# Performance work log

Measured on AMD Instinct MI355X. Metric: run time of the kernel, lower is better.

Reference implementation:

```python
"""Hybrid residual block for a chunk-causal streaming encoder (Hymba-style parallel head groups).

Each layer: h = RMSNorm(x); one combined input projection produces, for two parallel head groups,
  - multi-scale pooling mixer (PoolFormer style): value path (POOL_WIDTH) + SiLU gate path (POOL_WIDTH)
  - chunked attention with clipped relative-position bias (U2 / streaming Conformer style):
    q, k, v (ATTN_WIDTH each) + SiLU gate path (ATTN_WIDTH)
Branch outputs are gated, concatenated over head groups, passed through one output projection
and added to the residual stream. A final RMSNorm is applied after the stack.

Inputs:  x (BATCH, SEQ, D_MODEL) float32 plus per-layer parameters (leading DEPTH axis).
Output:  (BATCH, SEQ, D_MODEL).
"""
import math
import jax, jax.numpy as jnp
from jax import lax

D_MODEL = 1024
BATCH = 8
SEQ = 8192
DEPTH = 1

CHUNK = 64
MIX_WIDTH = D_MODEL
POOL_WIDTH = MIX_WIDTH // 2
ATTN_WIDTH = MIX_WIDTH - POOL_WIDTH
POOL_WINDOWS = (2, 4, 8, 16)
N_POOL_GROUPS = len(POOL_WINDOWS)
POOL_GROUP_DIM = POOL_WIDTH // N_POOL_GROUPS
HEAD_DIM = 64
N_HEADS = ATTN_WIDTH // HEAD_DIM
LEFT_CHUNKS = 8
BAND = (LEFT_CHUNKS + 1) * CHUNK
MAX_REL = 64
N_REL = 2 * MAX_REL + 1
IN_PROJ_WIDTH = 2 * POOL_WIDTH + 4 * ATTN_WIDTH
EPS = 1e-6
MASK_VALUE = -1e30


def rms_norm(x, g):
    xf = x.astype(jnp.float32)
    y = xf * lax.rsqrt(jnp.mean(xf * xf, axis=-1, keepdims=True) + EPS)
    return (y * g.astype(jnp.float32)).astype(x.dtype)


def multiscale_pool(v, pool_w, pool_scale):
    """Causal multi-scale pooling mixer. v: (B, S, POOL_WIDTH) -> (B, S, POOL_WIDTH)."""
    S = v.shape[1]
    vf = v.astype(jnp.float32)
    cs = jnp.pad(jnp.cumsum(vf, axis=1), ((0, 0), (1, 0), (0, 0)))
    t = jnp.arange(S)
    diffs = []
    for gi, w in enumerate(POOL_WINDOWS):
        sl = slice(gi * POOL_GROUP_DIM, (gi + 1) * POOL_GROUP_DIM)
        cs_g = cs[..., sl]
        lo = jnp.maximum(t + 1 - w, 0)
        win_sum = cs_g[:, 1:] - jnp.take(cs_g, lo, axis=1)
        count = (t + 1 - lo).astype(jnp.float32)[None, :, None]
        diffs.append(win_sum / count - vf[..., sl])
    d = jnp.stack(diffs, axis=2)
    y = jnp.einsum('bsgc,gcd->bsgd', d, pool_w.astype(jnp.float32))
    y = y.reshape(y.shape[0], S, POOL_WIDTH) * pool_scale.astype(jnp.float32)
    return y.astype(v.dtype)


def chunked_rel_attention(q, k, v, rel_bias):
    """Chunk-causal banded attention. q,k,v: (B, S, H, Dh); each chunk reads itself + LEFT_CHUNKS previous chunks."""
    B, S, H, Dh = q.shape
    n_chunks = S // CHUNK
    pad = LEFT_CHUNKS * CHUNK
    kp = jnp.pad(k, ((0, 0), (pad, 0), (0, 0), (0, 0)))
    vp = jnp.pad(v, ((0, 0), (pad, 0), (0, 0), (0, 0)))
    qc = jnp.moveaxis(q.reshape(B, n_chunks, CHUNK, H, Dh), 1, 0)
    i = jnp.arange(CHUNK)
    j = jnp.arange(BAND)
    rel = j[None, :] - pad - i[:, None]
    rel_idx = jnp.clip(rel, -MAX_REL, MAX_REL) + MAX_REL
    bias = rel_bias.astype(jnp.float32)[:, rel_idx]
    scale = 1.0 / math.sqrt(Dh)

    def one_chunk(args):
        c, qb = args
        start = c * CHUNK
        kb = lax.dynamic_slice_in_dim(kp, start, BAND, axis=1)
        vb = lax.dynamic_slice_in_dim(vp, start, BAND, axis=1)
        s = jnp.einsum('bqhd,bkhd->bhqk', qb, kb).astype(jnp.float32) * scale + bias[None]
        valid = (start + j - pad) >= 0
        s = jnp.where(valid[None, None, None, :], s, MASK_VALUE)
        p = jax.nn.softmax(s, axis=-1)
        return jnp.einsum('bhqk,bkhd->bqhd', p.astype(vb.dtype), vb)

    out = lax.map(one_chunk, (jnp.arange(n_chunks), qc))
    return jnp.moveaxis(out, 0, 1).reshape(B, S, H * Dh)


def setup_inputs(seed: int = 0) -> dict:
    key = jax.random.key(seed)
    ks = jax.random.split(key, 9)
    x = jax.random.normal(ks[0], (BATCH, SEQ, D_MODEL), jnp.float32)
    norm_gain = 1.0 + 0.02 * jax.random.normal(ks[1], (DEPTH, D_MODEL), jnp.float32)
    w_in = jax.random.normal(ks[2], (DEPTH, D_MODEL, IN_PROJ_WIDTH), jnp.float32) * D_MODEL ** -0.5
    pool_w = jax.random.normal(ks[3], (DEPTH, N_POOL_GROUPS, POOL_GROUP_DIM, POOL_GROUP_DIM), jnp.float32) * POOL_GROUP_DIM ** -0.5
    pool_scale = 1.0 + 0.02 * jax.random.normal(ks[4], (DEPTH, POOL_WIDTH), jnp.float32)
    rel_bias = 0.5 * jax.random.normal(ks[5], (DEPTH, N_HEADS, N_REL), jnp.float32)
    w_out = jax.random.normal(ks[6], (DEPTH, MIX_WIDTH, D_MODEL), jnp.float32) * MIX_WIDTH ** -0.5
    final_norm_gain = 1.0 + 0.02 * jax.random.normal(ks[7], (D_MODEL,), jnp.float32)
    return {"x": x, "norm_gain": norm_gain, "w_in": w_in, "pool_w": pool_w,
            "pool_scale": pool_scale, "rel_bias": rel_bias, "w_out": w_out,
            "final_norm_gain": final_norm_gain}


def reference(x, norm_gain, w_in, pool_w, pool_scale, rel_bias, w_out, final_norm_gain):
    B, S, _ = x.shape
    for layer in range(DEPTH):
        h = rms_norm(x, norm_gain[layer])
        proj = jnp.einsum('bsd,de->bse', h, w_in[layer])
        o = 0
        pool_v = proj[..., o:o + POOL_WIDTH]; o += POOL_WIDTH
        pool_g = proj[..., o:o + POOL_WIDTH]; o += POOL_WIDTH
        q = proj[..., o:o + ATTN_WIDTH]; o += ATTN_WIDTH
        k = proj[..., o:o + ATTN_WIDTH]; o += ATTN_WIDTH
        v = proj[..., o:o + ATTN_WIDTH]; o += ATTN_WIDTH
        attn_g = proj[..., o:o + ATTN_WIDTH]
        y_pool = multiscale_pool(pool_v, pool_w[layer], pool_scale[layer]) * jax.nn.silu(pool_g)
        qh = q.reshape(B, S, N_HEADS, HEAD_DIM)
        kh = k.reshape(B, S, N_HEADS, HEAD_DIM)
        vh = v.reshape(B, S, N_HEADS, HEAD_DIM)
        y_attn = chunked_rel_attention(qh, kh, vh, rel_bias[layer]) * jax.nn.silu(attn_g)
        y = jnp.concatenate([y_pool, y_attn], axis=-1)
        x = x + jnp.einsum('bse,ed->bsd', y, w_out[layer])
    return rms_norm(x, final_norm_gain)
```

## Files before the change

kernel.hip:

```cpp
#include <hip/hip_runtime.h>
#include <hip/hip_cooperative_groups.h>
#include <cstdio>
#include <cstdint>
namespace pg8 {
#define PG8_LAS __attribute__((address_space(3)))
typedef unsigned short bf16_t;
typedef short bf16x8 __attribute__((ext_vector_type(8)));
typedef float f32x4 __attribute__((ext_vector_type(4)));
typedef unsigned u32x4 __attribute__((ext_vector_type(4)));
constexpr int BM = 256, BK = 64, HALF = 128, HTB = HALF * BK * 2  , STAGE_BYTES = 8 * HTB, NXCD = 8, WGM = 8;

__host__ __device__ __forceinline__ int lds_byte(int r, int c) { const int st = (r >> 4) * 2 + (c >> 5), rr = r & 15, cc = c & 31, ob = rr * 64 + cc * 2; return st * 1024 + (ob ^ (((ob >> 9) & 1) << 5)); }
__host__ __device__ __forceinline__ void stage_rc(int b, int& R, int& C) { const int st = b / 1024, sb = b % 1024, swz = sb ^ (((sb >> 9) & 1) << 5); R = (st >> 1) * 16 + swz / 64; C = (st & 1) * 32 + (swz % 64) / 2; }
__host__ __device__ __forceinline__ int perm32(int rho) { const int n = rho >> 4, i = rho & 15; return 8 * (i >> 2) + 4 * n + (i & 3); }

struct Unit { int pm, pn; };
struct Gemm { const bf16_t* A; const bf16_t* Bt; int M, N, K; };

struct StaticOrder {
    int nM, nN, nwg, G, c;
    __host__ __device__ void init(int M, int N, int G_, int c_) { nM = M / BM; nN = N / BM; nwg = nM * nN; G = G_; c = c_; }
    __host__ __device__ bool next(int i, Unit& u) const {
        const long L = (long)i * G + c; if (L >= nwg) return false;
        int wgid = (int)L; { const int q = nwg / NXCD, r = nwg % NXCD, xcd = wgid % NXCD, off = wgid / NXCD; wgid = (xcd < r ? xcd * (q + 1) : r * (q + 1) + (xcd - r) * q) + off; }
        const int nig = WGM * nN, gid = wgid / nig, fm = gid * WGM, gsz = (nM - fm) < WGM ? (nM - fm) : WGM;
        u.pm = fm + ((wgid % nig) % gsz); u.pn = (wgid % nig) / gsz; return true;
    }
    __device__ __forceinline__ void a_ready(const Unit&) const {}
    __device__ __forceinline__ void done(const Unit&) const {}
};

__device__ __forceinline__ unsigned cvt_pk_bf16(float lo, float hi) { unsigned r; asm volatile("v_cvt_pk_bf16_f32 %0, %1, %2" : "=v"(r) : "v"(lo), "v"(hi)); return r; }
__device__ __forceinline__ unsigned short bf16_1(float v) { return (unsigned short)(cvt_pk_bf16(v, v) & 0xffffu); }
struct EpiProj {
    static constexpr bool PERM = true, AFTER_DRAIN = false;
    bf16_t* P; bf16_t* KF; bf16_t* VF;
    __device__ __forceinline__ void operator()(const f32x4 (&acc)[2][2][4][2], const Unit& u, int wr, int wc, int fr, int fq) const {
        const int row0 = u.pm * BM + wr * 64 + fr, col0 = u.pn * BM + wc * 32 + 8 * fq;
        if (u.pn == 6 || u.pn == 7) {
            const int b = row0 >> 13, s0 = row0 & 8191;
#pragma unroll
            for (int ai = 0; ai < 2; ++ai)
#pragma unroll
                for (int m = 0; m < 4; ++m) { const int s = s0 + ai * HALF + m * 16;
#pragma unroll
                    for (int bj = 0; bj < 2; ++bj) { const int ck = col0 - 1536 + bj * HALF, h = ck >> 6, d0 = ck & 63;
                        const size_t idx = ((((((size_t)(b * 8 + h) * 256 + (s >> 5)) * 4 + (d0 >> 4)) * 2 + ((d0 >> 3) & 1)) * 32 + (s & 31))) * 8;
                        const f32x4 v0 = acc[ai][bj][m][0], v1 = acc[ai][bj][m][1];
                        u32x4 w; w.x = cvt_pk_bf16(v0[0], v0[1]); w.y = cvt_pk_bf16(v0[2], v0[3]); w.z = cvt_pk_bf16(v1[0], v1[1]); w.w = cvt_pk_bf16(v1[2], v1[3]);
                        *(u32x4*)(KF + idx) = w; } }
        } else if (u.pn == 8 || u.pn == 9) {
            const int b = row0 >> 13, s0 = row0 & 8191;
#pragma unroll
            for (int ai = 0; ai < 2; ++ai)
#pragma unroll
                for (int m = 0; m < 4; ++m) { const int s = s0 + ai * HALF + m * 16;
                    const int sj = ((s >> 3) & 1) * 4 + (s & 3), shi = (s >> 2) & 1, ss2 = (s >> 4) & 1, sblk = s >> 5;
#pragma unroll
                    for (int bj = 0; bj < 2; ++bj) { const int cv = col0 - 2048 + bj * HALF, h = cv >> 6, d0 = cv & 63;
                        bf16_t* base = VF + (((((((size_t)(b * 8 + h) * 256 + sblk) * 2 + ss2) * 2 + (d0 >> 5)) * 2 + shi) * 32 + (d0 & 31))) * 8 + sj;
#pragma unroll
                        for (int n = 0; n < 2; ++n)
#pragma unroll
                            for (int e = 0; e < 4; ++e) base[(4 * n + e) * 8] = bf16_1(acc[ai][bj][m][n][e]); } }
        } else {
#pragma unroll
            for (int ai = 0; ai < 2; ++ai)
#pragma unroll
                for (int m = 0; m < 4; ++m) { bf16_t* rowp = P + (size_t)(row0 + ai * HALF + m * 16) * 3072 + col0;
#pragma unroll
                    for (int bj = 0; bj < 2; ++bj) { const f32x4 v0 = acc[ai][bj][m][0], v1 = acc[ai][bj][m][1];
                        u32x4 w; w.x = cvt_pk_bf16(v0[0], v0[1]); w.y = cvt_pk_bf16(v0[2], v0[3]); w.z = cvt_pk_bf16(v1[0], v1[1]); w.w = cvt_pk_bf16(v1[2], v1[3]);
                        *(u32x4*)(rowp + bj * HALF) = w; } }
        }
    }
};
struct EpiOut {
    static constexpr bool PERM = false, AFTER_DRAIN = false;
    const float* X; float* O; unsigned* part; unsigned* cnt; const float* gain;
    __device__ __forceinline__ void operator()(f32x4 (&acc)[2][2][4][2], const Unit& u, int wr, int wc, int fr, int fq) const {
        const int row0 = u.pm * BM + wr * 64 + fr, col0 = u.pn * BM + wc * 32 + 4 * fq;
#pragma unroll
        for (int ai = 0; ai < 2; ++ai)
#pragma unroll
            for (int m = 0; m < 4; ++m) { const int row = row0 + ai * HALF + m * 16; const size_t off = (size_t)row * 1024 + col0; float ss = 0.f;
#pragma unroll
                for (int bj = 0; bj < 2; ++bj)
#pragma unroll
                    for (int n = 0; n < 2; ++n) { const f32x4 xv = *(const f32x4*)(X + off + bj * HALF + n * 16); const f32x4 o = xv + acc[ai][bj][m][n];
                        acc[ai][bj][m][n] = o; ss += (o[0] * o[0] + o[1] * o[1]) + (o[2] * o[2] + o[3] * o[3]); }
                ss += __shfl_xor(ss, 16); ss += __shfl_xor(ss, 32);
                if (fq == 0) __hip_atomic_store(part + (size_t)row * 16 + u.pn * 4 + wc, __builtin_bit_cast(unsigned, ss), __ATOMIC_RELAXED, __HIP_MEMORY_SCOPE_AGENT); }
        asm volatile("s_waitcnt vmcnt(0)" ::: "memory");
        unsigned* cw = cnt + 64 * u.pm;
        if ((threadIdx.x & 63) == 0) __hip_atomic_fetch_add(cw, 1u, __ATOMIC_RELAXED, __HIP_MEMORY_SCOPE_AGENT);
        { unsigned sp = 0;
          while ((unsigned)__builtin_amdgcn_readfirstlane(__hip_atomic_load(cw, __ATOMIC_RELAXED, __HIP_MEMORY_SCOPE_AGENT)) < 32u) { __builtin_amdgcn_s_sleep(1); if (++sp > (1u << 22)) break; } }
        asm volatile("" ::: "memory");
        f32x4 gv[2][2];
#pragma unroll
        for (int bj = 0; bj < 2; ++bj)
#pragma unroll
            for (int n = 0; n < 2; ++n) gv[bj][n] = *(const f32x4*)(gain + col0 + bj * HALF + n * 16);
        unsigned long long w0[8], w1[8];
#pragma unroll
        for (int t = 0; t < 8; ++t) { const int row = row0 + (t >> 2) * HALF + (t & 3) * 16;
            const unsigned long long* pp = (const unsigned long long*)(part + (size_t)row * 16 + 4 * fq);
            w0[t] = __hip_atomic_load(pp, __ATOMIC_RELAXED, __HIP_MEMORY_SCOPE_AGENT); w1[t] = __hip_atomic_load(pp + 1, __ATOMIC_RELAXED, __HIP_MEMORY_SCOPE_AGENT); }
        asm volatile("" ::: "memory");
#pragma unroll
        for (int ai = 0; ai < 2; ++ai)
#pragma unroll
            for (int m = 0; m < 4; ++m) { const int t = ai * 4 + m; const int row = row0 + ai * HALF + m * 16; const size_t off = (size_t)row * 1024 + col0;
                float tot = (__builtin_bit_cast(float, (unsigned)w0[t]) + __builtin_bit_cast(float, (unsigned)(w0[t] >> 32))) + (__builtin_bit_cast(float, (unsigned)w1[t]) + __builtin_bit_cast(float, (unsigned)(w1[t] >> 32)));
                tot += __shfl_xor(tot, 16); tot += __shfl_xor(tot, 32);
                const float rstd = 1.0f / sqrtf(tot * (1.f / 1024.f) + 1e-6f);
#pragma unroll
                for (int bj = 0; bj < 2; ++bj)
#pragma unroll
                    for (int n = 0; n < 2; ++n) __builtin_nontemporal_store(acc[ai][bj][m][n] * rstd * gv[bj][n], (f32x4*)(O + off + bj * HALF + n * 16)); }
    }
};
template <class Epi, class Sched, bool ALIGN_EPI = false, bool SP2 = false>
__device__ __forceinline__ void gemm_phase(PG8_LAS unsigned char* lds, const Gemm g, const Sched& S, const Epi& E) {
    int tid_ = threadIdx.x; asm volatile("" : "+v"(tid_));
    const int tid = tid_, wid = __builtin_amdgcn_readfirstlane(tid >> 6), lane = tid & 63, wr = wid >> 2, wc = wid & 3, fr = lane & 15, fq = lane >> 4;
    const int K = g.K, nt = K / BK;
    unsigned voffA[2], voffB[2];
#pragma unroll
    for (int i = 0; i < 2; ++i) { int R, C; stage_rc(tid * 16 + i * 8192, R, C); const int Rb = Epi::PERM ? ((R & ~31) + perm32(R & 31)) : R;
        voffA[i] = (unsigned)(R * K + C) * 2u; voffB[i] = (unsigned)(Rb * K + C) * 2u; }
    const size_t kstep = (size_t)(BK * 2);
    const size_t hstep = (size_t)HALF * K * 2;
    const size_t tstep = 2 * hstep;
    const unsigned ldsw = (unsigned)wid * 1024u;
    const int aoff = lds_byte(wr * 64 + fr, fq * 8), boff = lds_byte(wc * 32 + fr, fq * 8);
#define PG8_SA(b, h) (((b) * 2 + (h)) * HTB)
#define PG8_SB(b, h) ((4 + (b) * 2 + (h)) * HTB)
#define PG8_STAGE(bufoff, gbase, voff) do { _Pragma("unroll") for (int _i = 0; _i < 2; ++_i) \
        __builtin_amdgcn_global_load_lds((const unsigned*)((const char*)(gbase) + (voff)[_i]), (PG8_LAS unsigned*)(lds + (bufoff) + ldsw + _i * 8192), 16, 0, 0); } while (0)
#define PG8_LDA(dst, b, h) do { _Pragma("unroll") for (int m = 0; m < 4; ++m) _Pragma("unroll") for (int k = 0; k < 2; ++k) dst[m][k] = *(const PG8_LAS bf16x8*)(lds + PG8_SA(b, h) + aoff + m * 2048 + k * 1024); } while (0)
#define PG8_LDB(dst, b, h) do { _Pragma("unroll") for (int n = 0; n < 2; ++n) _Pragma("unroll") for (int k = 0; k < 2; ++k) dst[n][k] = *(const PG8_LAS bf16x8*)(lds + PG8_SB(b, h) + boff + n * 2048 + k * 1024); } while (0)
#define PG8_MMA(ai, bj, At, Bt) do { __builtin_amdgcn_s_setprio(1); _Pragma("unroll") for (int m = 0; m < 4; ++m) _Pragma("unroll") for (int n = 0; n < 2; ++n) _Pragma("unroll") for (int k = 0; k < 2; ++k) \
        acc[ai][bj][m][n] = __builtin_amdgcn_mfma_f32_16x16x32_bf16(Bt[n][k], At[m][k], acc[ai][bj][m][n], 0, 0, 0); __builtin_amdgcn_s_setprio(0); } while (0)
#define PG8_WAIT_V(n) asm volatile("s_waitcnt vmcnt(" #n ")" ::: "memory")
#define PG8_WAIT_L(n) asm volatile("s_waitcnt lgkmcnt(" #n ")" ::: "memory")
#define PG8_BAR __builtin_amdgcn_s_barrier()
#define PG8_SCHED __builtin_amdgcn_sched_barrier(0)
    Unit cur, nxt; int ui = 0;
    if (!S.next(0, cur)) return;
    f32x4 acc[2][2][4][2];
#pragma unroll
    for (int a = 0; a < 2; ++a)
#pragma unroll
        for (int b = 0; b < 2; ++b)
#pragma unroll
            for (int m = 0; m < 4; ++m)
#pragma unroll
                for (int n = 0; n < 2; ++n) acc[a][b][m][n] = (f32x4){0.f, 0.f, 0.f, 0.f};
    bf16x8 At[4][2], B0[2][2], B1[2][2];
    const char* cA = (const char*)g.A + (size_t)cur.pm * tstep; const char* cB = (const char*)g.Bt + (size_t)cur.pn * tstep;
    S.a_ready(cur);
    if constexpr (SP2) {
        PG8_STAGE(PG8_SB(0, 0), cB, voffB); PG8_STAGE(PG8_SB(0, 1), cB + hstep, voffB); PG8_STAGE(PG8_SA(0, 0), cA, voffA); PG8_STAGE(PG8_SA(0, 1), cA + hstep, voffA);
        if (wr == 1) PG8_BAR;
        PG8_WAIT_V(2); PG8_BAR;
        PG8_STAGE(PG8_SB(1, 0), cB + kstep, voffB); PG8_STAGE(PG8_SA(1, 0), cA + kstep, voffA); PG8_STAGE(PG8_SB(1, 1), cB + hstep + kstep, voffB);
        PG8_WAIT_V(6); PG8_BAR;
    } else {
        PG8_STAGE(PG8_SB(0, 0), cB, voffB); PG8_STAGE(PG8_SA(0, 0), cA, voffA); PG8_STAGE(PG8_SB(0, 1), cB + hstep, voffB); PG8_STAGE(PG8_SA(0, 1), cA + hstep, voffA);
        if (wr == 1) PG8_BAR;
        PG8_WAIT_V(4); PG8_BAR;
        PG8_STAGE(PG8_SB(1, 0), cB + kstep, voffB); PG8_STAGE(PG8_SA(1, 0), cA + kstep, voffA); PG8_STAGE(PG8_SB(1, 1), cB + hstep + kstep, voffB);
        PG8_WAIT_V(6); PG8_BAR;
    }
    for (;;) {
        const bool has_next = S.next(ui + 1, nxt);
        const char* nA = has_next ? (const char*)g.A + (size_t)nxt.pm * tstep : cA; const char* nB = has_next ? (const char*)g.Bt + (size_t)nxt.pn * tstep : cB;
        for (int t = 0; t < nt; t += 2) {
            const bool last = (t == nt - 2);
            const char* a1 = cA + (size_t)(t + 1) * kstep;
            const char* a2 = last ? nA : cA + (size_t)(t + 2) * kstep; const char* b2 = last ? nB : cB + (size_t)(t + 2) * kstep;
            const char* a3 = a2 + kstep; const char* b3 = b2 + kstep;
            if (last && has_next) S.a_ready(nxt);
            if constexpr (SP2) {
            PG8_LDB(B0, 0, 0); PG8_LDB(B1, 0, 1); PG8_SCHED; PG8_LDA(At, 0, 0); PG8_STAGE(PG8_SA(1, 1), a1 + hstep, voffA);
            PG8_WAIT_V(8); PG8_WAIT_L(0); PG8_BAR; PG8_MMA(0, 0, At, B0); PG8_MMA(0, 1, At, B1); PG8_BAR; PG8_SCHED;
            PG8_LDA(At, 0, 1); PG8_STAGE(PG8_SB(0, 0), b2, voffB); PG8_STAGE(PG8_SB(0, 1), b2 + hstep, voffB); PG8_STAGE(PG8_SA(0, 0), a2, voffA);
            PG8_WAIT_V(8); PG8_WAIT_L(0); PG8_BAR; PG8_MMA(1, 0, At, B0); PG8_MMA(1, 1, At, B1); PG8_BAR; PG8_SCHED;
            PG8_LDB(B0, 1, 0); PG8_LDB(B1, 1, 1); PG8_SCHED; PG8_LDA(At, 1, 0); PG8_STAGE(PG8_SA(0, 1), a2 + hstep, voffA);
            PG8_WAIT_V(8); PG8_WAIT_L(0); PG8_BAR; PG8_MMA(0, 0, At, B0); PG8_MMA(0, 1, At, B1); PG8_BAR; PG8_SCHED;
            PG8_LDA(At, 1, 1); PG8_STAGE(PG8_SB(1, 0), b3, voffB); PG8_STAGE(PG8_SB(1, 1), b3 + hstep, voffB); PG8_STAGE(PG8_SA(1, 0), a3, voffA);
            PG8_WAIT_V(8); PG8_WAIT_L(0); PG8_BAR; PG8_MMA(1, 0, At, B0); PG8_MMA(1, 1, At, B1); PG8_BAR; PG8_SCHED;
            } else {
            PG8_LDB(B0, 0, 0); PG8_SCHED; PG8_LDA(At, 0, 0); PG8_STAGE(PG8_SA(1, 1), a1 + hstep, voffA);
            PG8_WAIT_L(8); PG8_BAR; PG8_WAIT_L(0); PG8_MMA(0, 0, At, B0); PG8_BAR; PG8_SCHED;
            PG8_LDB(B1, 0, 1); PG8_STAGE(PG8_SB(0, 0), b2, voffB);
            PG8_BAR; PG8_WAIT_L(0); PG8_MMA(0, 1, At, B1); PG8_BAR;
            PG8_LDA(At, 0, 1); PG8_STAGE(PG8_SA(0, 0), a2, voffA);
            PG8_BAR; PG8_WAIT_L(0); PG8_MMA(1, 0, At, B0); PG8_BAR; PG8_SCHED;
            PG8_STAGE(PG8_SB(0, 1), b2 + hstep, voffB);
            PG8_WAIT_V(6); PG8_BAR; PG8_MMA(1, 1, At, B1); PG8_BAR;
            PG8_LDB(B0, 1, 0); PG8_SCHED; PG8_LDA(At, 1, 0); PG8_STAGE(PG8_SA(0, 1), a2 + hstep, voffA);
            PG8_WAIT_L(8); PG8_BAR; PG8_WAIT_L(0); PG8_MMA(0, 0, At, B0); PG8_BAR; PG8_SCHED;
            PG8_LDB(B1, 1, 1); PG8_STAGE(PG8_SB(1, 0), b3, voffB);
            PG8_BAR; PG8_WAIT_L(0); PG8_MMA(0, 1, At, B1); PG8_BAR;
            PG8_LDA(At, 1, 1); PG8_STAGE(PG8_SA(1, 0), a3, voffA);
            PG8_BAR; PG8_WAIT_L(0); PG8_MMA(1, 0, At, B0); PG8_BAR; PG8_SCHED;
// ... 69 lines not shown
template <bool POOLF> __device__ __forceinline__ void p0_transpose_item(const float* W, int K, int N, bf16* WT, LAS float* scr, int item, int lane) {
    const int nblk = N / 32, kb = item / nblk, nb = item % nblk, k0 = 64 * kb, n0 = 32 * nb;
#pragma unroll 8
    for (int i = 0; i < 32; ++i) { const int kk = 2 * i + (lane >> 5); scr[kk * 33 + (lane & 31)] = W[(size_t)(k0 + kk) * N + n0 + (lane & 31)]; }
    asm volatile("s_waitcnt lgkmcnt(0)" ::: "memory");
    const int c = lane & 7;
#pragma unroll
    for (int j = 0; j < 4; ++j) { const int n = (lane >> 3) + 8 * j; const LAS float* s = scr + (8 * c) * 33 + n;
        u32x4 o; o.x = pk2(s[0 * 33], s[1 * 33]); o.y = pk2(s[2 * 33], s[3 * 33]); o.z = pk2(s[4 * 33], s[5 * 33]); o.w = pk2(s[6 * 33], s[7 * 33]);
        if (POOLF) { const int k = k0 + 8 * c, nn = n0 + n; *(u32x4*)(WT + (size_t)(((((k >> 4) * 4 + (nn >> 5)) * 2 + ((k >> 3) & 1)) * 32 + (nn & 31)) * 8)) = o; }
        else *(u32x4*)(WT + (size_t)(n0 + n) * K + k0 + 8 * c) = o; }
    asm volatile("s_waitcnt lgkmcnt(0)" ::: "memory");
}

typedef unsigned v4u __attribute__((ext_vector_type(4)));
#define XB_TMO      128
#define XB_XCNT(j)  (256  + 64 * (j))
#define XB_XSUB(j)  (1280 + 64 * (j))
#define XB_XGEN(j)  (2304 + 64 * (j))
#define XB_TOP      3328
#define XB_TOPGEN   3392
#define XCD_BAR_WORDS 3456
#define XB_SPIN_CAP (1u << 18)

__device__ __forceinline__ unsigned xb_ld(unsigned* p)              { return __hip_atomic_load(p, __ATOMIC_RELAXED, __HIP_MEMORY_SCOPE_AGENT); }
__device__ __forceinline__ unsigned xb_add(unsigned* p, unsigned v) { return __hip_atomic_fetch_add(p, v, __ATOMIC_RELAXED, __HIP_MEMORY_SCOPE_AGENT); }
__device__ __forceinline__ unsigned xb_xcc_id() { return (unsigned)__builtin_amdgcn_s_getreg((3 << 11) | 20) & 0xFu; }
#define XB_SPIN(cond, bar) do { unsigned _sp = 0; while (cond) { __builtin_amdgcn_s_sleep(1); \
    if ((++_sp & 255u) == 0u) { if (xb_ld(&(bar)[XB_TMO])) break; if (_sp > XB_SPIN_CAP) { atomicAdd(&(bar)[XB_TMO], 1u); break; } } } } while (0)

struct XcdBarrier {
    unsigned* bar; unsigned x;
    volatile LAS unsigned* st;
};

__device__ __forceinline__ XcdBarrier xcd_barrier_post(unsigned* bar, volatile LAS unsigned* st) {
    XcdBarrier b; b.bar = bar; b.x = xb_xcc_id(); b.st = st;
    if (threadIdx.x == 0) (void)xb_add(&bar[XB_XCNT(b.x)], 1u);
    return b;
}
__device__ __forceinline__ void xcd_barrier_complete(unsigned* bar, unsigned x, unsigned& nloc, unsigned& nx) {
    const unsigned G = gridDim.x * gridDim.y * gridDim.z;
    unsigned sum, cnt, mine, sp = 0u;
    for (;;) {
        sum = 0u; cnt = 0u; mine = 0u;
#pragma unroll
        for (unsigned j = 0; j < 16; ++j) { const unsigned c = xb_ld(&bar[XB_XCNT(j)]); sum += c; cnt += (c > 0u) ? 1u : 0u; mine = (j == x) ? c : mine; }
        if (sum == G) break;
        __builtin_amdgcn_s_sleep(1);
        if ((++sp & 255u) == 0u) { if (xb_ld(&bar[XB_TMO])) break; if (sp > XB_SPIN_CAP) { atomicAdd(&bar[XB_TMO], 1u); break; } }
    }
    nloc = mine > 0u ? mine : 1u; nx = cnt > 0u ? cnt : 1u;
}

__device__ __forceinline__ void xcd_barrier(const XcdBarrier& b) {
    asm volatile("s_waitcnt vmcnt(0)" ::: "memory");
    __syncthreads();
    if (threadIdx.x == 0) {
        unsigned* bar = b.bar;
        __builtin_amdgcn_s_waitcnt(0);
        unsigned nloc = b.st[0], nx = b.st[1];
        if (nloc == 0u) { xcd_barrier_complete(bar, b.x, nloc, nx); b.st[0] = nloc; b.st[1] = nx; }
        const unsigned old = xb_add(&bar[XB_XSUB(b.x)], 1u);
        const unsigned gen = old / nloc;
        if (old + 1u == (gen + 1u) * nloc) {
            __builtin_amdgcn_fence(__ATOMIC_RELEASE, "agent");
            asm volatile("s_waitcnt vmcnt(0)" ::: "memory");
            const unsigned og = xb_add(&bar[XB_TOP], 1u);
            const unsigned tg = og / nx;
            if (og + 1u == (tg + 1u) * nx) xb_add(&bar[XB_TOPGEN], 1u);
            else XB_SPIN(xb_ld(&bar[XB_TOPGEN]) == tg, bar);
            __builtin_amdgcn_fence(__ATOMIC_ACQUIRE, "agent");
            xb_add(&bar[XB_XGEN(b.x)], 1u);
            asm volatile("s_waitcnt vmcnt(0)" ::: "memory");
        } else {
            XB_SPIN(xb_ld(&bar[XB_XGEN(b.x)]) == gen, bar);
            __builtin_amdgcn_fence(__ATOMIC_ACQUIRE, "agent");
            asm volatile("s_waitcnt vmcnt(0)" ::: "memory");
        }
    }
    __syncthreads();
}

struct Args { const float* x; const float* norm_gain; const float* w_in; const float* pool_w; const float* pool_scale; const float* rel_bias; const float* w_out; const float* fgain; float* out; unsigned char* ws; };

constexpr int PROW = 272;
constexpr int WREG = 12800;
template <bool SCALE> __device__ __forceinline__ void epi_tile(LAS unsigned char* wl, const f32x16& v0, const f32x16& v1, float mul, const bf16* gbase, bf16* ybase, const float* scale, int lane) {
    LAS unsigned char* wp = wl + (lane & 31) * PROW + (lane >> 5) * 16;
#pragma unroll
    for (int i4 = 0; i4 < 4; ++i4) {
        *(LAS f32x4*)(wp + i4 * 32) = (f32x4){v0[4 * i4] * mul, v0[4 * i4 + 1] * mul, v0[4 * i4 + 2] * mul, v0[4 * i4 + 3] * mul};
        *(LAS f32x4*)(wp + 128 + i4 * 32) = (f32x4){v1[4 * i4] * mul, v1[4 * i4 + 1] * mul, v1[4 * i4 + 2] * mul, v1[4 * i4 + 3] * mul};
    }
    const int rr = lane >> 4, piece = lane & 15;
    f32x4 s = (f32x4){1.f, 1.f, 1.f, 1.f};
    if (SCALE) s = *(const f32x4*)(scale + 4 * piece);
#pragma unroll
    for (int it = 0; it < 8; ++it) { const int row = 4 * it + rr;
        const f32x4 x = *(const LAS f32x4*)(wl + row * PROW + piece * 16);
        const u32x2 gw = *(const u32x2*)(gbase + (size_t)row * NPROJ + 4 * piece);
        const float o0 = x[0] * s[0] * silu_f(bf_lo(gw.x)), o1 = x[1] * s[1] * silu_f(bf_hi(gw.x)), o2 = x[2] * s[2] * silu_f(bf_lo(gw.y)), o3 = x[3] * s[3] * silu_f(bf_hi(gw.y));
        u32x2 ow; ow.x = pkbf(o0, o1); ow.y = pkbf(o2, o3); *(u32x2*)(ybase + (size_t)row * DM + 4 * piece) = ow; }
}
template <int W> __device__ __forceinline__ void pool_unit(const bf16* proj, const bf16* pwf, const float* pool_scale, bf16* Y, LAS unsigned char* wl, int b, int c, int g, int th, int lane) {
    const int r32 = lane & 31, hi = lane >> 5;
    const int sb = c * CHUNK + th * 32, s = sb + r32; const size_t row = (size_t)b * SEQ + s;
#pragma unroll
    for (int i = 0; i < 12; ++i) { const int r0 = 4 * i + (lane >> 4), r = r0 < 46 ? r0 : 46, piece = lane & 15, u = sb - 15 + r, uc = u > 0 ? u : 0;
        u32x4 w = *(const u32x4*)(proj + ((size_t)b * SEQ + uc) * NPROJ + g * 128 + piece * 8);
        if (u < 0) w = (u32x4){0u, 0u, 0u, 0u};
        *(LAS u32x4*)(wl + r * PROW + piece * 16) = w; }
    const char* wt = (const char*)(pwf + (size_t)g * 128 * 128); const unsigned l16 = (unsigned)lane * 16u;
    const int cnt = (s + 1 < W) ? (s + 1) : W; const float inv = 1.f / (float)cnt;
    f32x16 acc[4];
#pragma unroll
    for (int db = 0; db < 4; ++db)
#pragma unroll
        for (int i = 0; i < 16; ++i) acc[db][i] = 0.f;
#pragma unroll 1
    for (int ks = 0; ks < 8; ++ks) {
        bf16x8 wf[4];
#pragma unroll
        for (int db = 0; db < 4; ++db) wf[db] = *(const bf16x8*)(wt + (ks * 4 + db) * 1024 + l16);
        float sum[8], own[8];
#pragma unroll
        for (int e = 0; e < 8; ++e) { sum[e] = 0.f; own[e] = 0.f; }
        const LAS unsigned char* rp = wl + (r32 + 15) * PROW + (2 * ks + hi) * 16;
#pragma unroll
        for (int i = 0; i < W; ++i) {
            const u32x4 w = *(const LAS u32x4*)(rp - i * PROW);
            const float f[8] = {bf_lo(w.x), bf_hi(w.x), bf_lo(w.y), bf_hi(w.y), bf_lo(w.z), bf_hi(w.z), bf_lo(w.w), bf_hi(w.w)};
#pragma unroll
            for (int e = 0; e < 8; ++e) { sum[e] += f[e]; if (i == 0) own[e] = f[e]; }
        }
        u32x4 o; o.x = pkbf(sum[0] * inv - own[0], sum[1] * inv - own[1]); o.y = pkbf(sum[2] * inv - own[2], sum[3] * inv - own[3]);
        o.z = pkbf(sum[4] * inv - own[4], sum[5] * inv - own[5]); o.w = pkbf(sum[6] * inv - own[6], sum[7] * inv - own[7]);
        const bf16x8 df = __builtin_bit_cast(bf16x8, o);
#pragma unroll
        for (int db = 0; db < 4; ++db) acc[db] = __builtin_amdgcn_mfma_f32_32x32x16_bf16(wf[db], df, acc[db], 0, 0, 0);
    }
    const size_t row0 = (size_t)b * SEQ + sb;
    epi_tile<true>(wl, acc[0], acc[1], 1.f, proj + row0 * NPROJ + (512 + g * 128), Y + row0 * DM + g * 128, pool_scale + g * 128, lane);
    epi_tile<true>(wl, acc[2], acc[3], 1.f, proj + row0 * NPROJ + (512 + g * 128 + 64), Y + row0 * DM + (g * 128 + 64), pool_scale + (g * 128 + 64), lane);
}
__device__ __forceinline__ void attn_unit(const bf16* proj, const bf16* KF, const bf16* VF, bf16* Y, const LAS float* tab, LAS unsigned char* wl, int b, int c, int h, int lane) {
    const int r32 = lane & 31, hi = lane >> 5;
    const int jstart = (c < 8) ? (8 - c) : 0;
    const char* kbase = (const char*)(KF + (size_t)(b * 8 + h) * 256 * 2048);
    const char* vbase = (const char*)(VF + (size_t)(b * 8 + h) * 256 * 2048);
    const unsigned l16 = (unsigned)lane * 16u;
    for (int qh = 0; qh < 2; ++qh) {
        const size_t rowq = (size_t)b * SEQ + c * CHUNK + qh * 32 + r32;
        bf16x8 qf[4];
#pragma unroll
        for (int ds = 0; ds < 4; ++ds) qf[ds] = *(const bf16x8*)(proj + rowq * NPROJ + 1024 + h * 64 + 16 * ds + 8 * hi);
        bf16x8 kf[8];
        { const int kblk = (c - 8 + jstart) * 2;
#pragma unroll
            for (int t = 0; t < 8; ++t) kf[t] = *(const bf16x8*)(kbase + (size_t)kblk * 4096 + t * 1024 + l16); }
        float m = -1e30f, l = 0.f; f32x16 o[2];
#pragma unroll
        for (int db = 0; db < 2; ++db)
#pragma unroll
            for (int i = 0; i < 16; ++i) o[db][i] = 0.f;
        const int dq = 4 * hi - (qh * 32 + r32);
        for (int j = jstart; j <= 8; ++j) {
            const int kblk = (c - 8 + j) * 2;
            f32x16 sc[2];
#pragma unroll
            for (int kb = 0; kb < 2; ++kb) {
#pragma unroll
                for (int i = 0; i < 16; ++i) sc[kb][i] = 0.f;
#pragma unroll
                for (int ds = 0; ds < 4; ++ds) sc[kb] = __builtin_amdgcn_mfma_f32_32x32x16_bf16(kf[kb * 4 + ds], qf[ds], sc[kb], 0, 0, 0);
            }
            __builtin_amdgcn_sched_barrier(0);
            bf16x8 vf[8];
#pragma unroll
            for (int t = 0; t < 8; ++t) vf[t] = *(const bf16x8*)(vbase + (size_t)kblk * 4096 + t * 1024 + l16);
            if (j < 8) {
#pragma unroll
                for (int t = 0; t < 8; ++t) kf[t] = *(const bf16x8*)(kbase + (size_t)(kblk + 2) * 4096 + t * 1024 + l16);
            }
            __builtin_amdgcn_sched_barrier(0);
            if (j <= 6) { const float b0 = tab[0];
#pragma unroll
                for (int kb = 0; kb < 2; ++kb)
#pragma unroll
                    for (int i = 0; i < 16; ++i) sc[kb][i] = sc[kb][i] * SCL + b0;
            } else {
                const LAS float* tp = tab + ((j == 8) ? 64 : (129 + 63)) + dq;
#pragma unroll
                for (int kb = 0; kb < 2; ++kb)
#pragma unroll
                    for (int i = 0; i < 16; ++i) sc[kb][i] = sc[kb][i] * SCL + tp[32 * kb + (i & 3) + 8 * (i >> 2)];
            }
            float mt = sc[0][0];
#pragma unroll
            for (int kb = 0; kb < 2; ++kb)
#pragma unroll
                for (int i = 0; i < 16; ++i) mt = fmaxf(mt, sc[kb][i]);
            mt = fmaxf(mt, __shfl_xor(mt, 32));
            const float mn = fmaxf(m, mt); const float alpha = __builtin_amdgcn_exp2f(m - mn); m = mn;
            float ls = 0.f;
#pragma unroll
            for (int kb = 0; kb < 2; ++kb)
#pragma unroll
                for (int i = 0; i < 16; ++i) { const float p = __builtin_amdgcn_exp2f(sc[kb][i] - mn); sc[kb][i] = p; ls += p; }
            l = l * alpha + ls;
#pragma unroll
            for (int db = 0; db < 2; ++db)
#pragma unroll
                for (int i = 0; i < 16; ++i) o[db][i] *= alpha;
#pragma unroll
            for (int kb = 0; kb < 2; ++kb)
#pragma unroll
                for (int s2 = 0; s2 < 2; ++s2) {
                    u32x4 pw; pw.x = pkbf(sc[kb][8 * s2 + 0], sc[kb][8 * s2 + 1]); pw.y = pkbf(sc[kb][8 * s2 + 2], sc[kb][8 * s2 + 3]);
                    pw.z = pkbf(sc[kb][8 * s2 + 4], sc[kb][8 * s2 + 5]); pw.w = pkbf(sc[kb][8 * s2 + 6], sc[kb][8 * s2 + 7]);
                    const bf16x8 pf = __builtin_bit_cast(bf16x8, pw);
#pragma unroll
                    for (int db = 0; db < 2; ++db) o[db] = __builtin_amdgcn_mfma_f32_32x32x16_bf16(vf[(kb * 2 + s2) * 2 + db], pf, o[db], 0, 0, 0);
                }
        }
        l += __shfl_xor(l, 32); const float inv = 1.f / l;
        const size_t row0 = (size_t)b * SEQ + c * CHUNK + qh * 32;
        epi_tile<false>(wl, o[0], o[1], inv, proj + row0 * NPROJ + (2560 + h * 64), Y + row0 * DM + (512 + h * 64), nullptr, lane);
    }
}

__global__ void __launch_bounds__(NWAVES * 64, 2) fwd_mega(Args a) {
    extern __shared__ __attribute__((aligned(16))) unsigned char lds[];
    cg::grid_group grid = cg::this_grid();
    const int tid = threadIdx.x, lane = tid & 63, wave = __builtin_amdgcn_readfirstlane(tid >> 6);
    const int G = gridDim.x, bx = blockIdx.x; const int vcu = (G % 8 == 0) ? (bx % 8) * (G / 8) + bx / 8 : bx;
    unsigned char* ws = a.ws;
    bf16* WinT = (bf16*)(ws + WS_WINT); bf16* WoutT = (bf16*)(ws + WS_WOUTT); bf16* PoolWT = (bf16*)(ws + WS_POOLWT);
    float* part = (float*)(ws + WS_PART); bf16* XN = (bf16*)(ws + WS_XN); bf16* PROJ = (bf16*)(ws + WS_PROJ); bf16* VF = (bf16*)(ws + WS_VT); bf16* KF = (bf16*)(ws + WS_KF); bf16* Y = (bf16*)(ws + WS_Y);
    const int gw = vcu * NWAVES + wave, NGW = G * NWAVES;
    volatile LAS unsigned* xst = (volatile LAS unsigned*)((LAS unsigned char*)lds + 131072);
    if (tid < 2) xst[tid] = 0u;
    __syncthreads();
    const XcdBarrier xbar = xcd_barrier_post((unsigned*)ws, xst);

    {
        LAS float* scr = (LAS float*)((LAS unsigned char*)lds + wave * 16384);
        constexpr int I_IN = (DM / 64) * (NPROJ / 32), I_OUT = (DM / 64) * (DM / 32), I_PW = (128 / 64) * (128 / 32);
        constexpr int NITEMS = I_IN + I_OUT + 4 * I_PW;
        for (int it = gw; it < NITEMS; it += NGW) {
            int r = it;
            if (r < I_IN) { p0_transpose_item<false>(a.w_in, DM, NPROJ, WinT, scr, r, lane); continue; } r -= I_IN;
            if (r < I_OUT) { p0_transpose_item<false>(a.w_out, DM, DM, WoutT, scr, r, lane); continue; } r -= I_OUT;
            const int g = r / I_PW; r -= g * I_PW;
            p0_transpose_item<true>(a.pool_w + (size_t)g * 128 * 128, 128, 128, PoolWT + (size_t)g * 128 * 128, scr, r, lane);
        }
        f32x4 gv[4];
#pragma unroll
        for (int j = 0; j < 4; ++j) gv[j] = ((const f32x4*)a.norm_gain)[lane + 64 * j];
        for (int m0 = gw * 8; m0 < M; m0 += NGW * 8) {
            f32x4 v[8][4];
#pragma unroll
            for (int r = 0; r < 8; ++r) { const f32x4* xr = (const f32x4*)(a.x + (size_t)(m0 + r) * DM) + lane;
#pragma unroll
                for (int j = 0; j < 4; ++j) v[r][j] = __builtin_nontemporal_load(xr + 64 * j); }
#pragma unroll
            for (int r = 0; r < 8; ++r) { float ss = 0.f;
#pragma unroll
                for (int j = 0; j < 4; ++j) ss += (v[r][j][0] * v[r][j][0] + v[r][j][1] * v[r][j][1]) + (v[r][j][2] * v[r][j][2] + v[r][j][3] * v[r][j][3]);
                const float rstd = 1.0f / sqrtf(wave_sum(ss) * (1.f / DM) + EPS);
                unsigned long long* o8 = (unsigned long long*)(XN + (size_t)(m0 + r) * DM) + lane;
#pragma unroll
                for (int j = 0; j < 4; ++j) { const f32x4 t = v[r][j] * rstd * gv[j]; o8[64 * j] = (unsigned long long)pkbf(t[0], t[1]) | ((unsigned long long)pkbf(t[2], t[3]) << 32); } }
        }
    }
    if (a.ws == nullptr) grid.sync();
    xcd_barrier(xbar);

    {
        pg8::Gemm g{XN, WinT, M, NPROJ, DM}; pg8::StaticOrder S; S.init(M, NPROJ, G, bx);
        pg8::EpiProj E{PROJ, KF, VF};
        pg8::gemm_phase<pg8::EpiProj, pg8::StaticOrder, PG8_ALIGN, PG8_SP2>((PG8_LAS unsigned char*)lds, g, S, E);
    }
    xcd_barrier(xbar);

    {
        LAS float* tab = (LAS float*)((LAS unsigned char*)lds + NWAVES * WREG);
        LAS unsigned char* wl = (LAS unsigned char*)lds + wave * WREG;
        for (int i = tid; i < 8 * 256; i += NWAVES * 64) { const int hh = i >> 8, e = i & 255;
            const int src_i = (e < 129) ? e : ((e - 129 - 63) > 0 ? (e - 129 - 63) : 0); tab[i] = a.rel_bias[hh * 129 + src_i] * LOG2E; }
        __syncthreads();
        for (int unit = vcu; unit < BATCH * NCHUNK; unit += G) {
            const int b = unit / NCHUNK, c = unit % NCHUNK;
            const int g = wave >> 1, th = wave & 1;
            int ln = lane; asm volatile("" : "+v"(ln));
            switch (g) {
                case 0: pool_unit<2>(PROJ, PoolWT, a.pool_scale, Y, wl, b, c, 0, th, ln); break;
                case 1: pool_unit<4>(PROJ, PoolWT, a.pool_scale, Y, wl, b, c, 1, th, ln); break;
                case 2: pool_unit<8>(PROJ, PoolWT, a.pool_scale, Y, wl, b, c, 2, th, ln); break;
                default: pool_unit<16>(PROJ, PoolWT, a.pool_scale, Y, wl, b, c, 3, th, ln); break;
            }
            asm volatile("" : "+v"(ln));
            attn_unit(PROJ, KF, VF, Y, tab + wave * 256, wl, b, c, wave, ln);
        }
    }
    xcd_barrier(xbar);

    {
        pg8::Gemm g{Y, WoutT, M, DM, DM}; pg8::StaticOrder S; S.init(M, DM, G, bx);
        pg8::EpiOut E{a.x, a.out, (unsigned*)part, (unsigned*)(ws + 65536), a.fgain};
        pg8::gemm_phase<pg8::EpiOut, pg8::StaticOrder, PG8_ALIGN, PG8_SP2>((PG8_LAS unsigned char*)lds, g, S, E);
    }
}

extern "C" void kernel_launch(void* const* d_in, const int* in_sizes, int n_in, void* d_out, int out_size, void* d_ws, size_t ws_size, hipStream_t stream) {
    static int grid = 0;
    if (grid == 0) {
        if (n_in != 8 || in_sizes[0] != M * DM || out_size != M * DM || ws_size < WS_END) { fprintf(stderr, "kernel_launch: unexpected shapes (n_in %d, in0 %d, out %d, ws %zu); nothing launched\n", n_in, n_in > 0 ? in_sizes[0] : -1, out_size, ws_size); grid = -1; return; }
        int dev = 0, cus = 0, per_cu = 0;
        if (hipGetDevice(&dev) != hipSuccess || hipDeviceGetAttribute(&cus, hipDeviceAttributeMultiprocessorCount, dev) != hipSuccess) { fprintf(stderr, "kernel_launch: device query failed\n"); grid = -1; return; }
        if (hipFuncSetAttribute((const void*)fwd_mega, hipFuncAttributeMaxDynamicSharedMemorySize, LDS_BYTES) != hipSuccess) { fprintf(stderr, "kernel_launch: hipFuncSetAttribute failed\n"); grid = -1; return; }
        if (hipOccupancyMaxActiveBlocksPerMultiprocessor(&per_cu, (const void*)fwd_mega, NWAVES * 64, LDS_BYTES) != hipSuccess || per_cu < 1) { fprintf(stderr, "kernel_launch: occupancy query gave %d blocks per CU\n", per_cu); (void)hipGetLastError(); grid = -1; return; }
        grid = cus * per_cu;
    }
    if (grid < 0) return;
    if (hipMemsetAsync(d_ws, 0, 65536 + 65536, stream) != hipSuccess) { fprintf(stderr, "kernel_launch: hipMemsetAsync failed\n"); return; }
    Args a{};
    a.x = (const float*)d_in[0]; a.norm_gain = (const float*)d_in[1]; a.w_in = (const float*)d_in[2]; a.pool_w = (const float*)d_in[3]; a.pool_scale = (const float*)d_in[4];
    a.rel_bias = (const float*)d_in[5]; a.w_out = (const float*)d_in[6]; a.fgain = (const float*)d_in[7]; a.out = (float*)d_out; a.ws = (unsigned char*)d_ws;
    void* args[] = {&a};
    hipError_t e = hipLaunchCooperativeKernel((const void*)fwd_mega, dim3(grid), dim3(NWAVES * 64), args, LDS_BYTES, stream);
    if (e != hipSuccess) fprintf(stderr, "kernel_launch: cooperative launch failed: %s (grid %d)\n", hipGetErrorString(e), grid);
}
```

Before: 958.3 us.

## Share K/V loads across both query halves and use permlane-swap reductions

The attention unit now processes both 32-row query halves inside a single key-block loop. Q is staged in LDS and K/V fragments are loaded once per block instead of once per half, with separate running max, sum and accumulators per half. Cross-lane reductions switch from __shfl_xor to permlane16/32 swap builtins, and lane and thread ids are computed with mbcnt plus scalar wave ids to save VGPRs. The goal is to halve K/V global traffic and cut shuffle cost, at the price of doubled accumulator registers, which may pressure occupancy.

After: 945.6 us. No clear change (-1.3%).

```diff
diff --git a/kernel.hip b/kernel.hip
--- a/kernel.hip
+++ b/kernel.hip
@@ -2,6 +2,9 @@
 #include <hip/hip_cooperative_groups.h>
 #include <cstdio>
 #include <cstdint>
+__device__ __forceinline__ float xsum32(float v) { auto rr = __builtin_amdgcn_permlane32_swap(__builtin_bit_cast(unsigned, v), __builtin_bit_cast(unsigned, v), false, false); return __builtin_bit_cast(float, (unsigned)rr[0]) + __builtin_bit_cast(float, (unsigned)rr[1]); }
+__device__ __forceinline__ float xmax32(float v) { auto rr = __builtin_amdgcn_permlane32_swap(__builtin_bit_cast(unsigned, v), __builtin_bit_cast(unsigned, v), false, false); return fmaxf(__builtin_bit_cast(float, (unsigned)rr[0]), __builtin_bit_cast(float, (unsigned)rr[1])); }
+__device__ __forceinline__ float xsum16(float v) { auto rr = __builtin_amdgcn_permlane16_swap(__builtin_bit_cast(unsigned, v), __builtin_bit_cast(unsigned, v), false, false); return __builtin_bit_cast(float, (unsigned)rr[0]) + __builtin_bit_cast(float, (unsigned)rr[1]); }
 namespace pg8 {
 #define PG8_LAS __attribute__((address_space(3)))
 typedef unsigned short bf16_t;
@@ -89,11 +92,11 @@
 #pragma unroll
                     for (int n = 0; n < 2; ++n) { const f32x4 xv = *(const f32x4*)(X + off + bj * HALF + n * 16); const f32x4 o = xv + acc[ai][bj][m][n];
                         acc[ai][bj][m][n] = o; ss += (o[0] * o[0] + o[1] * o[1]) + (o[2] * o[2] + o[3] * o[3]); }
-                ss += __shfl_xor(ss, 16); ss += __shfl_xor(ss, 32);
+                ss = xsum16(ss); ss = xsum32(ss);
                 if (fq == 0) __hip_atomic_store(part + (size_t)row * 16 + u.pn * 4 + wc, __builtin_bit_cast(unsigned, ss), __ATOMIC_RELAXED, __HIP_MEMORY_SCOPE_AGENT); }
         asm volatile("s_waitcnt vmcnt(0)" ::: "memory");
         unsigned* cw = cnt + 64 * u.pm;
-        if ((threadIdx.x & 63) == 0) __hip_atomic_fetch_add(cw, 1u, __ATOMIC_RELAXED, __HIP_MEMORY_SCOPE_AGENT);
+        if (__builtin_amdgcn_mbcnt_hi(~0u, __builtin_amdgcn_mbcnt_lo(~0u, 0u)) == 0u) __hip_atomic_fetch_add(cw, 1u, __ATOMIC_RELAXED, __HIP_MEMORY_SCOPE_AGENT);
         { unsigned sp = 0;
           while ((unsigned)__builtin_amdgcn_readfirstlane(__hip_atomic_load(cw, __ATOMIC_RELAXED, __HIP_MEMORY_SCOPE_AGENT)) < 32u) { __builtin_amdgcn_s_sleep(1); if (++sp > (1u << 22)) break; } }
         asm volatile("" ::: "memory");
@@ -113,7 +116,7 @@
 #pragma unroll
             for (int m = 0; m < 4; ++m) { const int t = ai * 4 + m; const int row = row0 + ai * HALF + m * 16; const size_t off = (size_t)row * 1024 + col0;
                 float tot = (__builtin_bit_cast(float, (unsigned)w0[t]) + __builtin_bit_cast(float, (unsigned)(w0[t] >> 32))) + (__builtin_bit_cast(float, (unsigned)w1[t]) + __builtin_bit_cast(float, (unsigned)(w1[t] >> 32)));
-                tot += __shfl_xor(tot, 16); tot += __shfl_xor(tot, 32);
+                tot = xsum16(tot); tot = xsum32(tot);
                 const float rstd = 1.0f / sqrtf(tot * (1.f / 1024.f) + 1e-6f);
 #pragma unroll
                 for (int bj = 0; bj < 2; ++bj)
@@ -122,8 +125,9 @@
     }
 };
 template <class Epi, class Sched, bool ALIGN_EPI = false, bool SP2 = false>
-__device__ __forceinline__ void gemm_phase(PG8_LAS unsigned char* lds, const Gemm g, const Sched& S, const Epi& E) {
-    int tid_ = threadIdx.x; asm volatile("" : "+v"(tid_));
+__device__ __forceinline__ void gemm_phase(PG8_LAS unsigned char* lds, const Gemm g, const Sched& S, const Epi& E, int wave_in) {
+    int wv_ = wave_in; asm volatile("" : "+s"(wv_));
+    int tid_ = (int)__builtin_amdgcn_mbcnt_hi(~0u, __builtin_amdgcn_mbcnt_lo(~0u, 0u)) + 64 * wv_; asm volatile("" : "+v"(tid_));
     const int tid = tid_, wid = __builtin_amdgcn_readfirstlane(tid >> 6), lane = tid & 63, wr = wid >> 2, wc = wid & 3, fr = lane & 15, fq = lane >> 4;
     const int K = g.K, nt = K / BK;
     unsigned voffA[2], voffB[2];
@@ -359,6 +363,7 @@
     __syncthreads();
 }
 
+__device__ __forceinline__ int lane_id() { int l = (int)__builtin_amdgcn_mbcnt_hi(~0u, __builtin_amdgcn_mbcnt_lo(~0u, 0u)); asm volatile("" : "+v"(l)); return l; }
 struct Args { const float* x; const float* norm_gain; const float* w_in; const float* pool_w; const float* pool_scale; const float* rel_bias; const float* w_out; const float* fgain; float* out; unsigned char* ws; };
 
 constexpr int PROW = 272;
@@ -370,15 +375,17 @@
         *(LAS f32x4*)(wp + i4 * 32) = (f32x4){v0[4 * i4] * mul, v0[4 * i4 + 1] * mul, v0[4 * i4 + 2] * mul, v0[4 * i4 + 3] * mul};
         *(LAS f32x4*)(wp + 128 + i4 * 32) = (f32x4){v1[4 * i4] * mul, v1[4 * i4 + 1] * mul, v1[4 * i4 + 2] * mul, v1[4 * i4 + 3] * mul};
     }
-    const int rr = lane >> 4, piece = lane & 15;
+    int lo_ = lane; asm volatile("" : "+v"(lo_));
+    const int rr = lo_ >> 4, piece = lo_ & 15;
+    const unsigned goff = (unsigned)(rr * NPROJ + 4 * piece), yoff = (unsigned)(rr * DM + 4 * piece);
     f32x4 s = (f32x4){1.f, 1.f, 1.f, 1.f};
     if (SCALE) s = *(const f32x4*)(scale + 4 * piece);
 #pragma unroll
     for (int it = 0; it < 8; ++it) { const int row = 4 * it + rr;
         const f32x4 x = *(const LAS f32x4*)(wl + row * PROW + piece * 16);
-        const u32x2 gw = *(const u32x2*)(gbase + (size_t)row * NPROJ + 4 * piece);
+        const u32x2 gw = *(const u32x2*)(gbase + (goff + (unsigned)(4 * it * NPROJ)));
         const float o0 = x[0] * s[0] * silu_f(bf_lo(gw.x)), o1 = x[1] * s[1] * silu_f(bf_hi(gw.x)), o2 = x[2] * s[2] * silu_f(bf_lo(gw.y)), o3 = x[3] * s[3] * silu_f(bf_hi(gw.y));
-        u32x2 ow; ow.x = pkbf(o0, o1); ow.y = pkbf(o2, o3); *(u32x2*)(ybase + (size_t)row * DM + 4 * piece) = ow; }
+        u32x2 ow; ow.x = pkbf(o0, o1); ow.y = pkbf(o2, o3); *(u32x2*)(ybase + (yoff + (unsigned)(4 * it * DM))) = ow; }
 }
 template <int W> __device__ __forceinline__ void pool_unit(const bf16* proj, const bf16* pwf, const float* pool_scale, bf16* Y, LAS unsigned char* wl, int b, int c, int g, int th, int lane) {
     const int r32 = lane & 31, hi = lane >> 5;
@@ -427,40 +434,50 @@
     const char* kbase = (const char*)(KF + (size_t)(b * 8 + h) * 256 * 2048);
     const char* vbase = (const char*)(VF + (size_t)(b * 8 + h) * 256 * 2048);
     const unsigned l16 = (unsigned)lane * 16u;
-    for (int qh = 0; qh < 2; ++qh) {
-        const size_t rowq = (size_t)b * SEQ + c * CHUNK + qh * 32 + r32;
-        bf16x8 qf[4];
-#pragma unroll
-        for (int ds = 0; ds < 4; ++ds) qf[ds] = *(const bf16x8*)(proj + rowq * NPROJ + 1024 + h * 64 + 16 * ds + 8 * hi);
-        bf16x8 kf[8];
-        { const int kblk = (c - 8 + jstart) * 2;
-#pragma unroll
-            for (int t = 0; t < 8; ++t) kf[t] = *(const bf16x8*)(kbase + (size_t)kblk * 4096 + t * 1024 + l16); }
-        float m = -1e30f, l = 0.f; f32x16 o[2];
+#pragma unroll
+    for (int qh = 0; qh < 2; ++qh) { const size_t rowq = (size_t)b * SEQ + c * CHUNK + qh * 32 + r32;
+#pragma unroll
+        for (int ds = 0; ds < 4; ++ds) { const bf16x8 q = *(const bf16x8*)(proj + rowq * NPROJ + 1024 + h * 64 + 16 * ds + 8 * hi); *(LAS bf16x8*)(wl + (qh * 4 + ds) * 1024 + l16) = q; } }
+    bf16x8 kf[8];
+    { const int kblk = (c - 8 + jstart) * 2;
+#pragma unroll
+        for (int t = 0; t < 8; ++t) kf[t] = *(const bf16x8*)(kbase + (size_t)kblk * 4096 + t * 1024 + l16); }
+    float m[2] = {-1e30f, -1e30f}, l[2] = {0.f, 0.f}; f32x16 o[2][2];
+#pragma unroll
+    for (int qh = 0; qh < 2; ++qh)
 #pragma unroll
         for (int db = 0; db < 2; ++db)
 #pragma unroll
-            for (int i = 0; i < 16; ++i) o[db][i] = 0.f;
-        const int dq = 4 * hi - (qh * 32 + r32);
-        for (int j = jstart; j <= 8; ++j) {
-            const int kblk = (c - 8 + j) * 2;
+            for (int i = 0; i < 16; ++i) o[qh][db][i] = 0.f;
+    for (int j = jstart; j <= 8; ++j) {
+        const int kblk = (c - 8 + j) * 2;
+        __builtin_amdgcn_sched_barrier(0);
+        bf16x8 vf[8];
+#pragma unroll
+        for (int t = 0; t < 8; ++t) vf[t] = *(const bf16x8*)(vbase + (size_t)kblk * 4096 + t * 1024 + l16);
+        __builtin_amdgcn_sched_barrier(0);
+#pragma unroll
+        for (int qh = 0; qh < 2; ++qh) {
+            const int dq = 4 * hi - (qh * 32 + r32);
             f32x16 sc[2];
-#pragma unroll
-            for (int kb = 0; kb < 2; ++kb) {
+            { bf16x8 qf[4];
+#pragma unroll
+              for (int ds = 0; ds < 4; ++ds) qf[ds] = *(const LAS bf16x8*)(wl + (qh * 4 + ds) * 1024 + l16);
+#pragma unroll
+              for (int kb = 0; kb < 2; ++kb) {
 #pragma unroll
                 for (int i = 0; i < 16; ++i) sc[kb][i] = 0.f;
 #pragma unroll
                 for (int ds = 0; ds < 4; ++ds) sc[kb] = __builtin_amdgcn_mfma_f32_32x32x16_bf16(kf[kb * 4 + ds], qf[ds], sc[kb], 0, 0, 0);
+              } }
+            if (qh == 1) {
+                __builtin_amdgcn_sched_barrier(0);
+                if (j < 8) {
+#pragma unroll
+                    for (int t = 0; t < 8; ++t) kf[t] = *(const bf16x8*)(kbase + (size_t)(kblk + 2) * 4096 + t * 1024 + l16);
+                }
+                __builtin_amdgcn_sched_barrier(0);
             }
-            __builtin_amdgcn_sched_barrier(0);
-            bf16x8 vf[8];
-#pragma unroll
-            for (int t = 0; t < 8; ++t) vf[t] = *(const bf16x8*)(vbase + (size_t)kblk * 4096 + t * 1024 + l16);
-            if (j < 8) {
-#pragma unroll
-                for (int t = 0; t < 8; ++t) kf[t] = *(const bf16x8*)(kbase + (size_t)(kblk + 2) * 4096 + t * 1024 + l16);
-            }
-            __builtin_amdgcn_sched_barrier(0);
             if (j <= 6) { const float b0 = tab[0];
 #pragma unroll
                 for (int kb = 0; kb < 2; ++kb)
@@ -478,18 +495,18 @@
             for (int kb = 0; kb < 2; ++kb)
 #pragma unroll
                 for (int i = 0; i < 16; ++i) mt = fmaxf(mt, sc[kb][i]);
-            mt = fmaxf(mt, __shfl_xor(mt, 32));
-            const float mn = fmaxf(m, mt); const float alpha = __builtin_amdgcn_exp2f(m - mn); m = mn;
+            mt = xmax32(mt);
+            const float mn = fmaxf(m[qh], mt); const float alpha = __builtin_amdgcn_exp2f(m[qh] - mn); m[qh] = mn;
             float ls = 0.f;
 #pragma unroll
             for (int kb = 0; kb < 2; ++kb)
 #pragma unroll
                 for (int i = 0; i < 16; ++i) { const float p = __builtin_amdgcn_exp2f(sc[kb][i] - mn); sc[kb][i] = p; ls += p; }
-            l = l * alpha + ls;
+            l[qh] = l[qh] * alpha + ls;
 #pragma unroll
             for (int db = 0; db < 2; ++db)
 #pragma unroll
-                for (int i = 0; i < 16; ++i) o[db][i] *= alpha;
+                for (int i = 0; i < 16; ++i) o[qh][db][i] *= alpha;
 #pragma unroll
             for (int kb = 0; kb < 2; ++kb)
 #pragma unroll
@@ -498,30 +515,34 @@
                     pw.z = pkbf(sc[kb][8 * s2 + 4], sc[kb][8 * s2 + 5]); pw.w = pkbf(sc[kb][8 * s2 + 6], sc[kb][8 * s2 + 7]);
                     const bf16x8 pf = __builtin_bit_cast(bf16x8, pw);
 #pragma unroll
-                    for (int db = 0; db < 2; ++db) o[db] = __builtin_amdgcn_mfma_f32_32x32x16_bf16(vf[(kb * 2 + s2) * 2 + db], pf, o[db], 0, 0, 0);
+                    for (int db = 0; db < 2; ++db) o[qh][db] = __builtin_amdgcn_mfma_f32_32x32x16_bf16(vf[(kb * 2 + s2) * 2 + db], pf, o[qh][db], 0, 0, 0);
                 }
         }
-        l += __shfl_xor(l, 32); const float inv = 1.f / l;
+    }
+#pragma unroll
+    for (int qh = 0; qh < 2; ++qh) {
+        const float lt = xsum32(l[qh]); const float inv = 1.f / lt;
         const size_t row0 = (size_t)b * SEQ + c * CHUNK + qh * 32;
-        epi_tile<false>(wl, o[0], o[1], inv, proj + row0 * NPROJ + (2560 + h * 64), Y + row0 * DM + (512 + h * 64), nullptr, lane);
+        epi_tile<false>(wl, o[qh][0], o[qh][1], inv, proj + row0 * NPROJ + (2560 + h * 64), Y + row0 * DM + (512 + h * 64), nullptr, lane);
     }
 }
 
 __global__ void __launch_bounds__(NWAVES * 64, 2) fwd_mega(Args a) {
     extern __shared__ __attribute__((aligned(16))) unsigned char lds[];
     cg::grid_group grid = cg::this_grid();
-    const int tid = threadIdx.x, lane = tid & 63, wave = __builtin_amdgcn_readfirstlane(tid >> 6);
+    const int wave = __builtin_amdgcn_readfirstlane((int)threadIdx.x >> 6);
     const int G = gridDim.x, bx = blockIdx.x; const int vcu = (G % 8 == 0) ? (bx % 8) * (G / 8) + bx / 8 : bx;
     unsigned char* ws = a.ws;
     bf16* WinT = (bf16*)(ws + WS_WINT); bf16* WoutT = (bf16*)(ws + WS_WOUTT); bf16* PoolWT = (bf16*)(ws + WS_POOLWT);
     float* part = (float*)(ws + WS_PART); bf16* XN = (bf16*)(ws + WS_XN); bf16* PROJ = (bf16*)(ws + WS_PROJ); bf16* VF = (bf16*)(ws + WS_VT); bf16* KF = (bf16*)(ws + WS_KF); bf16* Y = (bf16*)(ws + WS_Y);
     const int gw = vcu * NWAVES + wave, NGW = G * NWAVES;
     volatile LAS unsigned* xst = (volatile LAS unsigned*)((LAS unsigned char*)lds + 131072);
-    if (tid < 2) xst[tid] = 0u;
+    if (threadIdx.x < 2) xst[threadIdx.x] = 0u;
     __syncthreads();
     const XcdBarrier xbar = xcd_barrier_post((unsigned*)ws, xst);
 
     {
+        const int lane = lane_id();
         LAS float* scr = (LAS float*)((LAS unsigned char*)lds + wave * 16384);
         constexpr int I_IN = (DM / 64) * (NPROJ / 32), I_OUT = (DM / 64) * (DM / 32), I_PW = (128 / 64) * (128 / 32);
         constexpr int NITEMS = I_IN + I_OUT + 4 * I_PW;
@@ -557,13 +578,14 @@
     {
         pg8::Gemm g{XN, WinT, M, NPROJ, DM}; pg8::StaticOrder S; S.init(M, NPROJ, G, bx);
         pg8::EpiProj E{PROJ, KF, VF};
-        pg8::gemm_phase<pg8::EpiProj, pg8::StaticOrder, PG8_ALIGN, PG8_SP2>((PG8_LAS unsigned char*)lds, g, S, E);
+        pg8::gemm_phase<pg8::EpiProj, pg8::StaticOrder, PG8_ALIGN, PG8_SP2>((PG8_LAS unsigned char*)lds, g, S, E, wave);
     }
     xcd_barrier(xbar);
 
     {
         LAS float* tab = (LAS float*)((LAS unsigned char*)lds + NWAVES * WREG);
         LAS unsigned char* wl = (LAS unsigned char*)lds + wave * WREG;
+        const int lane = lane_id(), tid = wave * 64 + lane;
         for (int i = tid; i < 8 * 256; i += NWAVES * 64) { const int hh = i >> 8, e = i & 255;
             const int src_i = (e < 129) ? e : ((e - 129 - 63) > 0 ? (e - 129 - 63) : 0); tab[i] = a.rel_bias[hh * 129 + src_i] * LOG2E; }
         __syncthreads();
@@ -586,7 +608,7 @@
     {
         pg8::Gemm g{Y, WoutT, M, DM, DM}; pg8::StaticOrder S; S.init(M, DM, G, bx);
         pg8::EpiOut E{a.x, a.out, (unsigned*)part, (unsigned*)(ws + 65536), a.fgain};
-        pg8::gemm_phase<pg8::EpiOut, pg8::StaticOrder, PG8_ALIGN, PG8_SP2>((PG8_LAS unsigned char*)lds, g, S, E);
+        pg8::gemm_phase<pg8::EpiOut, pg8::StaticOrder, PG8_ALIGN, PG8_SP2>((PG8_LAS unsigned char*)lds, g, S, E, wave);
     }
 }
 
```
